# Optimization experiments

Measured on AMD Instinct MI355X. Metric: run time of the kernel, lower is better.

Reference implementation:

```python
import jax
import jax.numpy as jnp
from jax import lax

D_MODEL = 1024
BATCH = 8
SEQ = 4096
DEPTH = 4

GRID_W = 64
CTX_LEN = 256
N_HEADS = 4
D_INNER = 2 * D_MODEL
HEAD_V = D_INNER // N_HEADS
MLSTM_QK = D_MODEL
MLSTM_HEAD_QK = MLSTM_QK // N_HEADS
CONV_K = 3
GLA_KEY = D_MODEL // 2
GLA_HEAD_K = GLA_KEY // N_HEADS
GLA_RANK = 16
GLA_TAU = 16.0
RET_KEY = D_MODEL
RET_HEAD_K = RET_KEY // N_HEADS
ROPE_BASE = 10000.0
CHUNK = 64
NORM_EPS = 1e-6
NEG_INF = -1e30
MIXERS = ('mlstm', 'gla', 'retention')
MLSTM_IN = 2 * MLSTM_QK + 2 * D_INNER + 4 * N_HEADS
GLA_IN = 2 * GLA_KEY + 2 * D_INNER + 2 * GLA_RANK
RET_IN = 2 * RET_KEY + 2 * D_INNER


def rmsnorm(x, w):
    xf = x.astype(jnp.float32)
    y = xf * lax.rsqrt(jnp.mean(xf * xf, axis=-1, keepdims=True) + NORM_EPS)
    return (y * w.astype(jnp.float32)).astype(x.dtype)


def head_norm(y, w, center):
    if center:
        y = y - jnp.mean(y, axis=-1, keepdims=True)
    y = y * lax.rsqrt(jnp.mean(y * y, axis=-1, keepdims=True) + NORM_EPS)
    return y.reshape(y.shape[:2] + (-1,)) * w.astype(jnp.float32)


def flip_parts(t, n_ctx):
    return jnp.concatenate([jnp.flip(t[:, :n_ctx], axis=1), jnp.flip(t[:, n_ctx:], axis=1)], axis=1)


def to_chunks(t):
    b, l = t.shape[:2]
    return jnp.moveaxis(t.reshape((b, l // CHUNK, CHUNK) + t.shape[2:]), 1, 0)


def from_chunks(t):
    t = jnp.moveaxis(t, 0, 1)
    return t.reshape((t.shape[0], -1) + t.shape[3:])


def mlstm_scan(q, k, v, log_i, log_f):
    b_, _, h_, dk = q.shape
    dv = v.shape[-1]
    tri = jnp.tril(jnp.ones((CHUNK, CHUNK), dtype=bool))

    def step(carry, inp):
        c_st, n_st, m_st = carry
        qc, kc, vc, ic, fc = inp
        ic = ic.transpose(0, 2, 1)
        b = jnp.cumsum(fc.transpose(0, 2, 1), axis=-1)
        d = jnp.where(tri, b[..., :, None] - b[..., None, :] + ic[..., None, :], NEG_INF)
        inter = b + m_st[..., None]
        m_row = jnp.maximum(inter, jnp.max(d, axis=-1))
        s = jnp.einsum('bjhd,blhd->bhjl', qc, kc) * jnp.exp(d - m_row[..., None])
        w_inter = jnp.exp(inter - m_row)
        numer = (jnp.einsum('bhjl,blhv->bjhv', s, vc)
                 + jnp.einsum('bjhd,bhdv->bjhv', qc, c_st) * w_inter.transpose(0, 2, 1)[..., None])
        denom = jnp.sum(s, axis=-1) + jnp.einsum('bjhd,bhd->bhj', qc, n_st) * w_inter
        floor = jnp.maximum(jnp.abs(denom), jnp.exp(-m_row))
        h = numer / floor.transpose(0, 2, 1)[..., None]
        b_end = b[..., -1]
        g = b_end[..., None] - b + ic
        m_new = jnp.maximum(b_end + m_st, jnp.max(g, axis=-1))
        decay = jnp.exp(b_end + m_st - m_new)
        wk = kc * jnp.exp(g - m_new[..., None]).transpose(0, 2, 1)[..., None]
        c_new = decay[..., None, None] * c_st + jnp.einsum('blhd,blhv->bhdv', wk, vc)
        n_new = decay[..., None] * n_st + jnp.sum(wk, axis=1)
        return (c_new, n_new, m_new), h

    init = (jnp.zeros((b_, h_, dk, dv), jnp.float32),
            jnp.zeros((b_, h_, dk), jnp.float32),
            jnp.zeros((b_, h_), jnp.float32))
    _, hs = lax.scan(step, init, (to_chunks(q), to_chunks(k), to_chunks(v), to_chunks(log_i), to_chunks(log_f)))
    return from_chunks(hs)


def decay_scan(q, k, v, log_a):
    b_, _, h_, dk = q.shape
    dv = v.shape[-1]
    per_channel = log_a.shape[-1] > 1
    tri = jnp.tril(jnp.ones((CHUNK, CHUNK), dtype=bool))

    def step(s_st, inp):
        qc, kc, vc, ac = inp
        b = jnp.cumsum(ac, axis=1)
        if per_channel:
            rel = jnp.where(tri[None, :, :, None, None], b[:, :, None] - b[:, None], NEG_INF)
            s = jnp.einsum('bjhd,blhd,bjlhd->bhjl', qc, kc, jnp.exp(rel))
        else:
            rel = jnp.where(tri[None, :, :, None], b[:, :, None, :, 0] - b[:, None, :, :, 0], NEG_INF)
            s = jnp.einsum('bjhd,blhd->bhjl', qc, kc) * jnp.exp(rel).transpose(0, 3, 1, 2)
        o = jnp.einsum('bhjl,blhv->bjhv', s, vc) + jnp.einsum('bjhd,bhdv->bjhv', qc * jnp.exp(b), s_st)
        b_end = b[:, -1:]
        s_new = (jnp.exp(b_end[:, 0])[..., None] * s_st
                 + jnp.einsum('blhd,blhv->bhdv', kc * jnp.exp(b_end - b), vc))
        return s_new, o

    init = jnp.zeros((b_, h_, dk, dv), jnp.float32)
    _, os_ = lax.scan(step, init, (to_chunks(q), to_chunks(k), to_chunks(v), to_chunks(log_a)))
    return from_chunks(os_)


def bidirectional(scan_fn, n_ctx, shared, fw, bw):
    out_fw = scan_fn(*shared, *fw)
    out_bw = scan_fn(*[flip_parts(t, n_ctx) for t in shared], *[flip_parts(t, n_ctx) for t in bw])
    return out_fw + flip_parts(out_bw, n_ctx)


def axial_rope(t):
    s, dh = t.shape[1], t.shape[-1]
    quarter = dh // 4
    pos = jnp.arange(s, dtype=jnp.int32)
    row = (pos // GRID_W).astype(jnp.float32)
    col = (pos % GRID_W).astype(jnp.float32)
    inv_freq = ROPE_BASE ** (-jnp.arange(quarter, dtype=jnp.float32) / quarter)

    def rot(u, p):
        ang = p[:, None] * inv_freq[None, :]
        cos = jnp.cos(ang)[None, :, None, :]
        sin = jnp.sin(ang)[None, :, None, :]
        u1, u2 = u[..., :quarter], u[..., quarter:]
        return jnp.concatenate([u1 * cos - u2 * sin, u1 * sin + u2 * cos], axis=-1)

    return jnp.concatenate([rot(t[..., :dh // 2], row), rot(t[..., dh // 2:], col)], axis=-1)


def grid_conv(u_ctx, u_lat, conv_w, conv_b):
    b, s, ch = u_lat.shape
    n_ctx = u_ctx.shape[1]
    rows = s // GRID_W
    lat = lax.conv_general_dilated(u_lat.reshape(b, rows, GRID_W, ch), conv_w[:, :, None, :],
                                   window_strides=(1, 1), padding='SAME',
                                   dimension_numbers=('NHWC', 'HWIO', 'NHWC'),
                                   feature_group_count=ch).reshape(b, s, ch)
    w1 = conv_w[CONV_K // 2]
    pad = jnp.pad(u_ctx, ((0, 0), (CONV_K // 2, CONV_K // 2), (0, 0)))
    ctx_out = sum(pad[:, i:i + n_ctx] * w1[i] for i in range(CONV_K))
    return jnp.concatenate([ctx_out, lat], axis=1) + conv_b


def mlstm_mixer(u, n_ctx, in_w, conv_w, conv_b, gate_b, head_norm_w):
    b, l, _ = u.shape
    p = u @ in_w
    qk, v, z, gates = jnp.split(p, [2 * MLSTM_QK, 2 * MLSTM_QK + D_INNER, 2 * MLSTM_QK + 2 * D_INNER], axis=-1)
    qk = jax.nn.silu(grid_conv(qk[:, :n_ctx], qk[:, n_ctx:], conv_w, conv_b))
    q, k = jnp.split(qk, 2, axis=-1)
    q = q.reshape(b, l, N_HEADS, MLSTM_HEAD_QK).astype(jnp.float32)
    k = k.reshape(b, l, N_HEADS, MLSTM_HEAD_QK).astype(jnp.float32) * (MLSTM_HEAD_QK ** -0.5)
    v = v.reshape(b, l, N_HEADS, HEAD_V).astype(jnp.float32)
    g = gates.astype(jnp.float32) + gate_b.astype(jnp.float32)
    i_fw, f_fw, i_bw, f_bw = jnp.split(g, 4, axis=-1)
    h = bidirectional(mlstm_scan, n_ctx, (q, k, v),
                      (i_fw, jax.nn.log_sigmoid(f_fw)), (i_bw, jax.nn.log_sigmoid(f_bw)))
    h = head_norm(h, head_norm_w, center=True)
    return (h * jax.nn.silu(z.astype(jnp.float32))).astype(u.dtype)


def gla_mixer(u, n_ctx, in_w, gk_w2, gk_b, head_norm_w):
    b, l, _ = u.shape
    p = u @ in_w
    q, k, v, z, lr = jnp.split(p, [GLA_KEY, 2 * GLA_KEY, 2 * GLA_KEY + D_INNER, 2 * GLA_KEY + 2 * D_INNER], axis=-1)
    q = q.reshape(b, l, N_HEADS, GLA_HEAD_K).astype(jnp.float32) * (GLA_HEAD_K ** -0.5)
    k = k.reshape(b, l, N_HEADS, GLA_HEAD_K).astype(jnp.float32)
    v = v.reshape(b, l, N_HEADS, HEAD_V).astype(jnp.float32)
    lr_fw, lr_bw = jnp.split(lr, 2, axis=-1)

    def log_alpha(code, w2, bias):
        pre = jnp.einsum('blr,rk->blk', code, w2).astype(jnp.float32) + bias.astype(jnp.float32)
        return (jax.nn.log_sigmoid(pre) / GLA_TAU).reshape(b, l, N_HEADS, GLA_HEAD_K)

    o = bidirectional(decay_scan, n_ctx, (q, k, v),
                      (log_alpha(lr_fw, gk_w2[0], gk_b[0]),), (log_alpha(lr_bw, gk_w2[1], gk_b[1]),))
    o = head_norm(o, head_norm_w, center=False)
    return (o * jax.nn.silu(z.astype(jnp.float32))).astype(u.dtype)


def retention_mixer(u, n_ctx, in_w, decay_logit, head_norm_w):
    b, l, _ = u.shape
    p = u @ in_w
    q, k, v, z = jnp.split(p, [RET_KEY, 2 * RET_KEY, 2 * RET_KEY + D_INNER], axis=-1)
    q = q.reshape(b, l, N_HEADS, RET_HEAD_K).astype(jnp.float32)
    k = k.reshape(b, l, N_HEADS, RET_HEAD_K).astype(jnp.float32)
    q = jnp.concatenate([q[:, :n_ctx], axial_rope(q[:, n_ctx:])], axis=1)
    k = jnp.concatenate([k[:, :n_ctx], axial_rope(k[:, n_ctx:])], axis=1) * (RET_HEAD_K ** -0.5)
    v = v.reshape(b, l, N_HEADS, HEAD_V).astype(jnp.float32)
    log_gamma = jax.nn.log_sigmoid(decay_logit.astype(jnp.float32))
    la_fw = jnp.broadcast_to(log_gamma[0][None, None, :, None], (b, l, N_HEADS, 1))
    la_bw = jnp.broadcast_to(log_gamma[1][None, None, :, None], (b, l, N_HEADS, 1))
    o = bidirectional(decay_scan, n_ctx, (q, k, v), (la_fw,), (la_bw,))
    o = head_norm(o, head_norm_w, center=True)
    return (o * jax.nn.silu(z.astype(jnp.float32))).astype(u.dtype)


def hybrid_layer(kind, ctx_h, lat_h, c, c_ctx, norm_w, ada_w, ada_b, out_w, mixer_params, last):
    n_ctx = ctx_h.shape[1]
    ada_lat = jax.nn.silu(c) @ ada_w + ada_b
    ada_ctx = jax.nn.silu(c_ctx) @ ada_w + ada_b
    sh_l, sc_l, g_l = jnp.split(ada_lat[:, None, :], 3, axis=-1)
    sh_c, sc_c, g_c = jnp.split(ada_ctx, 3, axis=-1)
    u = jnp.concatenate([rmsnorm(ctx_h, norm_w) * (1 + sc_c) + sh_c,
                         rmsnorm(lat_h, norm_w) * (1 + sc_l) + sh_l], axis=1)
    if kind == 'mlstm':
        y = mlstm_mixer(u, n_ctx, *mixer_params)
    elif kind == 'gla':
        y = gla_mixer(u, n_ctx, *mixer_params)
    else:
        y = retention_mixer(u, n_ctx, *mixer_params)
    lat_h = lat_h + g_l * (y[:, n_ctx:] @ out_w)
    if not last:
        ctx_h = ctx_h + g_c * (y[:, :n_ctx] @ out_w)
    return ctx_h, lat_h


def setup_inputs(seed: int = 0) -> dict:
    key = jax.random.key(seed)
    keys = iter(jax.random.split(key, 64))

    def rnd(shape, std):
        return std * jax.random.normal(next(keys), shape, jnp.float32)

    inputs = {
        'x': rnd((BATCH, SEQ, D_MODEL), 1.0),
        'c': rnd((BATCH, D_MODEL), 1.0),
        'ctx': rnd((BATCH, CTX_LEN, D_MODEL), 1.0),
        'c_ctx': rnd((D_MODEL,), 1.0),
    }
    for i in range(DEPTH):
        kind = MIXERS[i % len(MIXERS)]
# ... rest of the reference not shown
```

## Files before the change

### kernel.hip

```cpp
#include <hip/hip_runtime.h>
#include <hip/hip_cooperative_groups.h>
#include <cstdio>
namespace cg = cooperative_groups;

#define LAS __attribute__((address_space(3)))
#define DI __device__ __forceinline__
typedef unsigned short bf16_t;
typedef short bf16x8 __attribute__((ext_vector_type(8)));
typedef short s16x4 __attribute__((ext_vector_type(4)));
typedef float f32x4 __attribute__((ext_vector_type(4)));
typedef float f32x2 __attribute__((ext_vector_type(2)));
typedef unsigned u32x4 __attribute__((ext_vector_type(4)));
typedef unsigned u32x2 __attribute__((ext_vector_type(2)));
typedef __bf16 bfv2 __attribute__((ext_vector_type(2)));
typedef LAS unsigned char* lds_t;

constexpr int MTOK = 34816, LTOK = 4352, NCHK = 68;
constexpr size_t SZ_BIG = (size_t)MTOK * 2048 * 2;
constexpr size_t OFF_R0 = 0;
constexpr size_t OFF_RO = SZ_BIG;
constexpr size_t OFF_RQ = 2 * SZ_BIG;
constexpr size_t OFF_RK = OFF_RQ + SZ_BIG / 2;
constexpr size_t OFF_RS = OFF_RK + SZ_BIG / 2;
constexpr size_t SZ_S = (size_t)2 * 8 * 4 * 68 * 4096 * 2;
// ... 8 lines not shown
constexpr size_t OFF_SF = OFF_SR + SZ_SCAL;
constexpr size_t OFF_SK = OFF_SF + SZ_SCAL;
constexpr size_t OFF_RSUM = OFF_SK + SZ_SCAL;
constexpr size_t OFF_DECS = OFF_RSUM + SZ_SCAL;
constexpr size_t OFF_DEC = OFF_DECS + 32768;
constexpr size_t OFF_ADA = OFF_DEC + (size_t)2 * 8 * 4 * 68 * 128 * 4;
constexpr size_t OFF_OCB = OFF_ADA + (size_t)4 * 9 * 3072 * 4;
constexpr size_t OFF_TAB = OFF_OCB + (size_t)8 * 256 * 2048 * 2;
constexpr size_t OFF_BAR = OFF_TAB + 4096;
constexpr size_t OFF_STATS = OFF_BAR + 16384;
constexpr size_t WS_END = OFF_STATS + (size_t)MTOK * 4 * 8;
constexpr int LDS_BYTES = 147456;

#ifndef REP_GEMM
#define REP_GEMM 1
#endif
#ifndef REP_SCAN
#define REP_SCAN 1
#endif
#ifndef REP_P3
#define REP_P3 1
#endif
#ifndef REP_SYNC
#define REP_SYNC 0
#endif
#ifndef REP_P5D
#define REP_P5D 0
#endif
#ifndef REP_OUTD
#define REP_OUTD 0
#endif
#ifndef REP_P0
#define REP_P0 1
#endif
#ifndef REP_P1F
#define REP_P1F 1
#endif
#ifndef REP_P1
#define REP_P1 1
#endif
struct Params { const float* in[38]; float* out; unsigned char* ws; };

DI int otid() { int t = threadIdx.x; asm volatile("" : "+v"(t)); return t; }
DI int obid() { int t = blockIdx.x; asm volatile("" : "+s"(t)); return t; }
struct PP { float* out; unsigned char* ws; };
DI PP launder(const Params& p) { PP q; q.out = p.out; q.ws = p.ws; asm volatile("" : "+s"(q.out), "+s"(q.ws)); return q; }
DI PP launder(const PP& p) { PP q = p; asm volatile("" : "+s"(q.out), "+s"(q.ws)); return q; }
DI const float* tin(const PP& p, int i) { return ((const float* const*)(p.ws + OFF_TAB))[i]; }
DI float bf2f(unsigned b) { return __uint_as_float(b << 16); }
DI unsigned pack2(float a, float b) { f32x2 f = {a, b}; bfv2 r = __builtin_convertvector(f, bfv2); return __builtin_bit_cast(unsigned, r); }
DI bf16_t f2bf(float a) { return (bf16_t)(pack2(a, 0.f) & 0xffffu); }
DI float lo_f(unsigned w) { return __uint_as_float(w << 16); }
DI float hi_f(unsigned w) { return __uint_as_float(w & 0xffff0000u); }
DI float siluf(float v) { return v / (1.f + __expf(-v)); }
DI float logsig(float x) { return fminf(x, 0.f) - __logf(1.f + __expf(-fabsf(x))); }
DI int lbase(int l) { return l == 0 ? 4 : (l == 1 ? 13 : (l == 2 ? 21 : 28)); }
DI int lkind(int l) { return l == 1 ? 1 : (l == 2 ? 2 : 0); }
DI float shx(float v, int mask, int lane) { return __int_as_float(__builtin_amdgcn_ds_bpermute((lane ^ mask) << 2, __float_as_int(v))); }
DI float shup(float v, int o, int lane) { return __int_as_float(__builtin_amdgcn_ds_bpermute((lane - o) << 2, __float_as_int(v))); }
DI float wsum(float v, int lane) {
#pragma unroll
    for (int o = 32; o >= 1; o >>= 1) v += shx(v, o, lane);
    return v; }
DI const float* hrow(const PP& p, int row, int l) {
    const int b = row / LTOK, t = row - b * LTOK;
    if (l == 0) return t < 256 ? tin(p, 2) + (size_t)(b * 256 + t) * 1024 : tin(p, 0) + (size_t)(b * 4096 + t - 256) * 1024;
    return t < 256 ? (const float*)(p.ws + OFF_HCTX) + (size_t)(b * 256 + t) * 1024 : p.out + (size_t)(b * 4096 + t - 256) * 1024;
}

#define XB_TMO      128
#define XB_XCNT(j)  (256  + 64 * (j))
#define XB_XSUB(j)  (1280 + 64 * (j))
#define XB_XGEN(j)  (2304 + 64 * (j))
#define XB_TOP      3328
#define XB_TOPGEN   3392
#define XCD_BAR_WORDS 3456
#define XB_SPIN_CAP (1u << 22)
DI unsigned xb_ld(unsigned* p)              { return __hip_atomic_load(p, __ATOMIC_RELAXED, __HIP_MEMORY_SCOPE_AGENT); }
DI unsigned xb_add(unsigned* p, unsigned v) { return __hip_atomic_fetch_add(p, v, __ATOMIC_RELAXED, __HIP_MEMORY_SCOPE_AGENT); }
DI unsigned xb_xcc_id() { return (unsigned)__builtin_amdgcn_s_getreg((3 << 11) | 20) & 0xFu; }
#define XB_SPIN(cond, bar) do { unsigned _sp = 0; while (cond) { __builtin_amdgcn_s_sleep(1); \
    if ((++_sp & 255u) == 0u) { if (xb_ld(&(bar)[XB_TMO])) break; if (_sp > XB_SPIN_CAP) { atomicAdd(&(bar)[XB_TMO], 1u); break; } } } } while (0)
struct XcdBarrier { unsigned* bar; unsigned x; volatile LAS unsigned* st; };
DI XcdBarrier xcd_barrier_post(unsigned* bar, volatile LAS unsigned* st) {
    XcdBarrier b; b.bar = bar; b.x = xb_xcc_id(); b.st = st;
    if (threadIdx.x == 0) (void)xb_add(&bar[XB_XCNT(b.x)], 1u);
    return b;
}
DI void xcd_barrier_complete(unsigned* bar, unsigned x, unsigned& nloc, unsigned& nx) {
    const unsigned G = gridDim.x * gridDim.y * gridDim.z;
    unsigned sum, cnt, mine, sp = 0u;
    for (;;) {
        sum = 0u; cnt = 0u; mine = 0u;
#pragma unroll
        for (unsigned j = 0; j < 16; ++j) { const unsigned c = xb_ld(&bar[XB_XCNT(j)]); sum += c; cnt += (c > 0u) ? 1u : 0u; mine = (j == x) ? c : mine; }
        if (sum == G) break;
        __builtin_amdgcn_s_sleep(1);
        if ((++sp & 255u) == 0u) { if (xb_ld(&bar[XB_TMO])) break; if (sp > XB_SPIN_CAP) { atomicAdd(&bar[XB_TMO], 1u); break; } }
    }
    nloc = mine > 0u ? mine : 1u; nx = cnt > 0u ? cnt : 1u;
}
DI void xcd_barrier(const Params& pin, lds_t lds) {
    const PP p = launder(pin);
    XcdBarrier b; b.bar = (unsigned*)(p.ws + OFF_BAR); b.st = (volatile LAS unsigned*)(lds + LDS_BYTES - 16);
    asm volatile("s_waitcnt vmcnt(0)" ::: "memory");
    __syncthreads();
    if (threadIdx.x == 0) {
        unsigned* bar = b.bar; b.x = xb_xcc_id();
        __builtin_amdgcn_s_waitcnt(0);
        unsigned nloc = b.st[0], nx = b.st[1];
        if (nloc == 0u) { xcd_barrier_complete(bar, b.x, nloc, nx); b.st[0] = nloc; b.st[1] = nx; }
        const unsigned old = xb_add(&bar[XB_XSUB(b.x)], 1u);
        const unsigned gen = old / nloc;
        if (old + 1u == (gen + 1u) * nloc) {
            __builtin_amdgcn_fence(__ATOMIC_RELEASE, "agent");
            asm volatile("s_waitcnt vmcnt(0)" ::: "memory");
            const unsigned og = xb_add(&bar[XB_TOP], 1u);
            const unsigned tg = og / nx;
            if (og + 1u == (tg + 1u) * nx) xb_add(&bar[XB_TOPGEN], 1u);
            else XB_SPIN(xb_ld(&bar[XB_TOPGEN]) == tg, bar);
            __builtin_amdgcn_fence(__ATOMIC_ACQUIRE, "agent");
            xb_add(&bar[XB_XGEN(b.x)], 1u);
            asm volatile("s_waitcnt vmcnt(0)" ::: "memory");
        } else {
            XB_SPIN(xb_ld(&bar[XB_XGEN(b.x)]) == gen, bar);
            __builtin_amdgcn_fence(__ATOMIC_ACQUIRE, "agent");
            asm volatile("s_waitcnt vmcnt(0)" ::: "memory");
        }
    }
    __syncthreads();
}

#define MFMA16(a, b, c) __builtin_amdgcn_mfma_f32_16x16x32_bf16((a), (b), (c), 0, 0, 0)

namespace pg8 {
constexpr int BM = 256, BK = 64, HALF = 128, HTB = HALF * BK * 2, NXCD = 8, WGM = 8;
DI int lds_byte(int r, int c) { const int st = (r >> 4) * 2 + (c >> 5), rr = r & 15, cc = c & 31, ob = rr * 64 + cc * 2; return st * 1024 + (ob ^ (((ob >> 9) & 1) << 5)); }
DI void stage_rc(int b, int& R, int& C) { const int st = b / 1024, sb = b % 1024, swz = sb ^ (((sb >> 9) & 1) << 5); R = (st >> 1) * 16 + swz / 64; C = (st & 1) * 32 + (swz % 64) / 2; }
DI int perm32(int rho) { const int n = rho >> 4, i = rho & 15; return 8 * (i >> 2) + 4 * n + (i & 3); }
struct Unit { int pm, pn; };
struct Gemm { const bf16_t* A; const bf16_t* Bt; int M, N, K; };
struct StaticOrder {
    int nM, nN, nwg, G, c;
    DI void init(int M, int N, int G_, int c_) { nM = M / BM; nN = N / BM; nwg = nM * nN; G = G_; c = c_; }
    DI bool next(int i, Unit& u) const {
        const long L = (long)i * G + c; if (L >= nwg) return false;
        int wgid = (int)L; { const int q = nwg / NXCD, r = nwg % NXCD, xcd = wgid % NXCD, off = wgid / NXCD; wgid = (xcd < r ? xcd * (q + 1) : r * (q + 1) + (xcd - r) * q) + off; }
        const int nig = WGM * nN, gid = wgid / nig, fm = gid * WGM, gsz = (nM - fm) < WGM ? (nM - fm) : WGM;
        u.pm = fm + ((wgid % nig) % gsz); u.pn = (wgid % nig) / gsz; return true;
    }
};

template <class Epi>
DI void gemm_phase(lds_t lds, const Gemm g, const StaticOrder& S, const Epi& E) {
    const int tid = otid(), wid = __builtin_amdgcn_readfirstlane(tid >> 6), lane = tid & 63, wr = wid >> 2, wc = wid & 3, fr = lane & 15, fq = lane >> 4;
    const int K = g.K, nt = K / BK;
    unsigned voffA[2], voffB[2];
#pragma unroll
    for (int i = 0; i < 2; ++i) { int R, C; stage_rc(tid * 16 + i * 8192, R, C); const int Rb = Epi::PERM ? ((R & ~31) + perm32(R & 31)) : R;
        voffA[i] = (unsigned)(R * K + C) * 2u; voffB[i] = (unsigned)(Rb * K + C) * 2u; }
    const size_t kstep = (size_t)(BK * 2);
    const size_t hstep = (size_t)HALF * K * 2;
    const size_t tstep = 2 * hstep;
    const unsigned ldsw = (unsigned)wid * 1024u;
    const int aoff = lds_byte(wr * 64 + fr, fq * 8), boff = lds_byte(wc * 32 + fr, fq * 8);
#define PG8_SA(b, h) (((b) * 2 + (h)) * HTB)
#define PG8_SB(b, h) ((4 + (b) * 2 + (h)) * HTB)
#define PG8_STAGE(bufoff, gbase, voff) do { _Pragma("unroll") for (int _i = 0; _i < 2; ++_i) \
        __builtin_amdgcn_global_load_lds((const unsigned*)((const char*)(gbase) + (voff)[_i]), (LAS unsigned*)(lds + (bufoff) + ldsw + _i * 8192), 16, 0, 0); } while (0)
#define PG8_LDA(dst, b, h) do { _Pragma("unroll") for (int m = 0; m < 4; ++m) _Pragma("unroll") for (int k = 0; k < 2; ++k) dst[m][k] = *(const LAS bf16x8*)(lds + PG8_SA(b, h) + aoff + m * 2048 + k * 1024); } while (0)
#define PG8_LDB(dst, b, h) do { _Pragma("unroll") for (int n = 0; n < 2; ++n) _Pragma("unroll") for (int k = 0; k < 2; ++k) dst[n][k] = *(const LAS bf16x8*)(lds + PG8_SB(b, h) + boff + n * 2048 + k * 1024); } while (0)
#define PG8_MMA(ai, bj, At, Bt) do { __builtin_amdgcn_s_setprio(1); _Pragma("unroll") for (int m = 0; m < 4; ++m) _Pragma("unroll") for (int n = 0; n < 2; ++n) _Pragma("unroll") for (int k = 0; k < 2; ++k) \
        acc[ai][bj][m][n] = __builtin_amdgcn_mfma_f32_16x16x32_bf16(Bt[n][k], At[m][k], acc[ai][bj][m][n], 0, 0, 0); __builtin_amdgcn_s_setprio(0); } while (0)
#define PG8_WAIT_V(n) asm volatile("s_waitcnt vmcnt(" #n ")" ::: "memory")
#define PG8_WAIT_L(n) asm volatile("s_waitcnt lgkmcnt(" #n ")" ::: "memory")
#define PG8_BAR __builtin_amdgcn_s_barrier()
#define PG8_SCHED __builtin_amdgcn_sched_barrier(0)
    Unit cur, nxt; int ui = 0;
    if (!S.next(0, cur)) return;
    f32x4 acc[2][2][4][2];
#pragma unroll
    for (int a = 0; a < 2; ++a)
#pragma unroll
        for (int b = 0; b < 2; ++b)
#pragma unroll
            for (int m = 0; m < 4; ++m)
#pragma unroll
                for (int n = 0; n < 2; ++n) acc[a][b][m][n] = (f32x4){0.f, 0.f, 0.f, 0.f};
    bf16x8 At[4][2], B0[2][2], B1[2][2];
    const char* cA = (const char*)g.A + (size_t)cur.pm * tstep; const char* cB = (const char*)g.Bt + (size_t)cur.pn * tstep;
    PG8_STAGE(PG8_SB(0, 0), cB, voffB); PG8_STAGE(PG8_SA(0, 0), cA, voffA); PG8_STAGE(PG8_SB(0, 1), cB + hstep, voffB); PG8_STAGE(PG8_SA(0, 1), cA + hstep, voffA);
    if (wr == 1) PG8_BAR;
    PG8_WAIT_V(4); PG8_BAR;
    PG8_STAGE(PG8_SB(1, 0), cB + kstep, voffB); PG8_STAGE(PG8_SA(1, 0), cA + kstep, voffA); PG8_STAGE(PG8_SB(1, 1), cB + hstep + kstep, voffB);
    PG8_WAIT_V(6); PG8_BAR;
    for (;;) {
        const bool has_next = S.next(ui + 1, nxt);
        const char* nA = has_next ? (const char*)g.A + (size_t)nxt.pm * tstep : cA; const char* nB = has_next ? (const char*)g.Bt + (size_t)nxt.pn * tstep : cB;
        for (int t = 0; t < nt; t += 2) {
            const bool last = (t == nt - 2);
            const char* a1 = cA + (size_t)(t + 1) * kstep;
            const char* a2 = last ? nA : cA + (size_t)(t + 2) * kstep; const char* b2 = last ? nB : cB + (size_t)(t + 2) * kstep;
// ... 458 lines not shown
                    for (int t = 0; t < 2; ++t) { const int ll = 32 * cbp + 16 * t + fr; const float cl = fC[dd * 64 + ll];
#pragma unroll
                        for (int i = 0; i < 4; ++i) { const int j = 16 * rb + 4 * fq + i; const bool ok = dd == 0 ? (ll <= j) : (ll >= j);
                            const float a = t == 0 ? a0[i] : a1[i];
                            const float v = ok ? (kind == 1 ? a : a * __expf(fA[dd * 64 + j] + cl)) : 0.f;
                            const bf16_t hb = f2bf(v); St[j * 64 + ll] = hb; rs[i] += bf2f(hb); } }
                    if (kind == 0) {
#pragma unroll
                        for (int i = 0; i < 4; ++i) { float s = rs[i]; s += shx(s, 1, lane); s += shx(s, 2, lane); s += shx(s, 4, lane); s += shx(s, 8, lane);
                            if (fr == 0) rsl[(dd * 2 + cbp) * 64 + 16 * rb + 4 * fq + i] = s; }
                    }
                }
            }
            if (kind != 1) {
#pragma unroll
                for (int i = 0; i < 4; ++i) { const int pi = tid + 512 * i, j = pi >> 5, d8 = pi & 31;
                    *(u32x4*)(Qs + (size_t)(row0 + j) * 1024 + h * 256 + d8 * 8) = *(const LAS u32x4*)(Qt + j * QSTR + d8 * 16); }
            } else {
#pragma unroll
                for (int i = 0; i < 2; ++i) { const int pi = tid + 512 * i, j = pi >> 4, d8 = pi & 15;
                    *(u32x4*)(Qs + (size_t)pass * MTOK * 512 + (size_t)(row0 + j) * 512 + h * 128 + d8 * 8) = *(const LAS u32x4*)(Qt + j * QSTR + d8 * 16); }
            }
            {
                lds_t Ksrc = kind == 1 ? Kh : Kt;
                bf16_t* KTt = KTg + (size_t)((kind == 1 ? ((pass * 8 + b) * 4 + h) : (b * 4 + h)) * 68 + c) * (DK * 64);
#pragma unroll
                for (int i = 0; i < DK / 64; ++i) { const int pi = tid + 512 * i, d = pi >> 3, l8 = pi & 7;
                    unsigned x[8];
#pragma unroll
                    for (int e = 0; e < 8; ++e) x[e] = *(const LAS bf16_t*)(Ksrc + (l8 * 8 + e) * QSTR + d * 2);
                    u32x4 w; w.x = x[0] | (x[1] << 16); w.y = x[2] | (x[3] << 16); w.z = x[4] | (x[5] << 16); w.w = x[6] | (x[7] << 16);
                    *(u32x4*)(KTt + d * 64 + l8 * 8) = w; }
            }
            __syncthreads();
            if (kind == 0 && tid < 128) { const int dir = tid >> 6, jj = tid & 63;
                RSUM[(size_t)((dir * 8 + b) * 4 + h) * LTOK + c * 64 + jj] = rsl[(dir * 2) * 64 + jj] + rsl[(dir * 2 + 1) * 64 + jj]; }
        }
    }
}

template <int DK>
struct ScanState { f32x4 st[DK / 16]; float nreg; };

template <int DK>
DI void scan_steps(const Params& pin, lds_t lds, int kind, int item, int s_lo, int s_hi, ScanState<DK>& S) {
    const PP p = launder(pin);
    constexpr int QSTR = DK * 2 + 16, NT = DK / 16;
    const int tid = otid(), wid = tid >> 6, lane = tid & 63, fr = lane & 15, fq = lane >> 4;
    const int xcd = item & 7, slot = item >> 3, bh = xcd * 4 + (slot >> 3), sub = slot & 7, dir = sub >> 2, vs = sub & 3, b = bh >> 2, h = bh & 3;
    lds_t Ql = lds, KTl = lds + 64 * QSTR, VTl = KTl + DK * 144, Sl = VTl + 128 * 144;
    LAS float* misc = (LAS float*)(Sl + 64 * 144);
    LAS float* rl = misc; LAS float* rsl = misc + 64; LAS float* fll = misc + 128; LAS float* qnl = misc + 192; LAS float* decl = misc + 256;
    LAS float* nl = misc + 384;
    const bf16_t* Qg = (const bf16_t*)(p.ws + OFF_RQ) + (kind == 1 ? (size_t)dir * MTOK * 512 : 0);
    const int ldq = kind == 1 ? 512 : 1024;
    const bf16_t* KTg = (const bf16_t*)(p.ws + OFF_RK); const bf16_t* VT = (const bf16_t*)(p.ws + OFF_R0); const bf16_t* Sg = (const bf16_t*)(p.ws + OFF_RS);
    const float* SR = (const float*)(p.ws + OFF_SR); const float* SF = (const float*)(p.ws + OFF_SF); const float* SK = (const float*)(p.ws + OFF_SK);
    const float* RSUM = (const float*)(p.ws + OFF_RSUM); const float* DECS = (const float*)(p.ws + OFF_DECS); const float* DEC = (const float*)(p.ws + OFF_DEC);
    bf16_t* Og = (bf16_t*)(p.ws + OFF_RO); bf16_t* OCB = (bf16_t*)(p.ws + OFF_OCB);
    const int dbh = (dir * 8 + b) * 4 + h;
    u32x4 pq[DK / 64], pk[DK / 64], pv[2], ps; float pks = 1.f;
    float prq[DK / 64], prs = 0.f, pfl = 1.f, pdec = 1.f, pdsc = 1.f;
#pragma unroll
    for (int i = 0; i < DK / 64; ++i) prq[i] = 1.f;
    const int l8 = tid & 7;
    const unsigned voffO = (unsigned)(fr * 2048 + 16 * wid + 4 * fq) * 2u;
    const unsigned voffF = (unsigned)tid * 4u, voffR = (unsigned)(tid / (DK / 8)) * 4u;
    const unsigned voffQ = (unsigned)((tid / (DK / 8)) * ldq + (tid % (DK / 8)) * 8) * 2u, voffT = (unsigned)tid * 16u, voffV = (unsigned)((tid >> 3) * MTOK + l8 * 8) * 2u;
    const __amdgpu_buffer_rsrc_t rs_ws = __builtin_amdgcn_make_buffer_rsrc((void*)p.ws, (short)0, (int)WS_END, 0x00020000);
    const unsigned qdir_ = (unsigned)OFF_RQ + (kind == 1 ? (unsigned)dir * (unsigned)(MTOK * 512 * 2) : 0u);
#define SCAN_ISSUE(sn) do { \
        const int c_ = chunk_of(dir, (sn)), row0_ = b * LTOK + c_ * 64; const unsigned sidx4_ = (unsigned)(dbh * LTOK + c_ * 64) * 4u; \
        const unsigned qs_ = qdir_ + (unsigned)(row0_ * ldq + h * DK) * 2u; \
        _Pragma("unroll") for (int i = 0; i < DK / 64; ++i) pq[i] = __builtin_amdgcn_raw_buffer_load_b128(rs_ws, voffQ, qs_ + (unsigned)(i * (4096 / DK) * ldq * 2), 0); \
        const unsigned ks_ = (unsigned)OFF_RK + (unsigned)(((kind == 1 ? dbh : (b * 4 + h)) * 68 + c_) * (DK * 64)) * 2u; \
        _Pragma("unroll") for (int i = 0; i < DK / 64; ++i) pk[i] = __builtin_amdgcn_raw_buffer_load_b128(rs_ws, voffT, ks_ + (unsigned)(i * 8192), 0); \
        if (kind != 1 && tid < 64) pks = __builtin_bit_cast(float, __builtin_amdgcn_raw_buffer_load_b32(rs_ws, voffF, (unsigned)OFF_SK + sidx4_, 0)); \
        const unsigned vs_ = (unsigned)OFF_R0 + (unsigned)((h * 512 + vs * 128) * MTOK + row0_) * 2u; \
        _Pragma("unroll") for (int i = 0; i < 2; ++i) pv[i] = __builtin_amdgcn_raw_buffer_load_b128(rs_ws, voffV, vs_ + (unsigned)(i * 64 * MTOK * 2), 0); \
        ps = __builtin_amdgcn_raw_buffer_load_b128(rs_ws, voffT, (unsigned)OFF_RS + (unsigned)((dbh * 68 + c_) * 4096) * 2u, 0); \
        if (kind != 1) { _Pragma("unroll") for (int i = 0; i < DK / 64; ++i) prq[i] = __builtin_bit_cast(float, __builtin_amdgcn_raw_buffer_load_b32(rs_ws, voffR, (unsigned)OFF_SR + sidx4_ + (unsigned)(i * (4096 / DK) * 4), 0)); } \
        if (kind == 0 && tid < 64) { prs = __builtin_bit_cast(float, __builtin_amdgcn_raw_buffer_load_b32(rs_ws, voffF, (unsigned)OFF_RSUM + sidx4_, 0)); \
                                     pfl = __builtin_bit_cast(float, __builtin_amdgcn_raw_buffer_load_b32(rs_ws, voffF, (unsigned)OFF_SF + sidx4_, 0)); } \
        if (kind == 1 && tid < 128) pdec = __builtin_bit_cast(float, __builtin_amdgcn_raw_buffer_load_b32(rs_ws, voffF, (unsigned)OFF_DEC + (unsigned)((dbh * 68 + c_) * 128) * 4u, 0)); \
        if (kind != 1) pdsc = DECS[dbh * 68 + c_]; \
    } while (0)
    SCAN_ISSUE(s_lo);
    for (int s = s_lo; s < s_hi; ++s) {
        const int c = chunk_of(dir, s), row0 = b * LTOK + c * 64, par = s & 1;
        {
#pragma unroll
            for (int i = 0; i < DK / 64; ++i) { const int pi = tid + 512 * i, j = pi / (DK / 8), d8 = pi % (DK / 8);
                u32x4 v = pq[i];
                if (kind != 1) { const float r = prq[i]; v.x = pack2(lo_f(v.x) * r, hi_f(v.x) * r); v.y = pack2(lo_f(v.y) * r, hi_f(v.y) * r); v.z = pack2(lo_f(v.z) * r, hi_f(v.z) * r); v.w = pack2(lo_f(v.w) * r, hi_f(v.w) * r); }
                *(LAS u32x4*)(Ql + j * QSTR + d8 * 16) = v; }
#pragma unroll
            for (int i = 0; i < DK / 64; ++i) { const int pi = tid + 512 * i, d = pi >> 3;
                *(LAS u32x4*)(KTl + d * 144 + l8 * 16) = pk[i]; }
#pragma unroll
            for (int i = 0; i < 2; ++i) { const int pi = tid + 512 * i, vr = pi >> 3; *(LAS u32x4*)(VTl + vr * 144 + l8 * 16) = pv[i]; }
            *(LAS u32x4*)(Sl + (tid >> 3) * 144 + l8 * 16) = ps;
            if (kind == 0 && tid < 64) { rsl[tid] = prs; fll[tid] = pfl; }
            if (kind != 1 && tid < 64) rl[tid] = pks;
            if (kind == 1 && tid < 128) decl[tid] = pdec;
        }
        const float dsc = pdsc;
        __syncthreads();
        u32x2 oo[4];
        if (s >= 36) {
#pragma unroll
            for (int rb = 0; rb < 4; ++rb) oo[rb] = __builtin_amdgcn_raw_buffer_load_b64(rs_ws, voffO, (unsigned)OFF_RO + (unsigned)((row0 + 16 * rb) * 2048 + h * 512 + vs * 128) * 2u, 0); }
        if (s + 1 < s_hi) SCAN_ISSUE(s + 1);
        if (kind == 0) {
            { const int j = tid >> 3, part = tid & 7; float a = 0.f;
#pragma unroll
              for (int q = 0; q < 4; ++q) { const u32x4 v = *(const LAS u32x4*)(Ql + j * QSTR + (part * 32 + q * 8) * 2);
                  const f32x4 n0 = *(const LAS f32x4*)(nl + par * 256 + part * 32 + q * 8), n1 = *(const LAS f32x4*)(nl + par * 256 + part * 32 + q * 8 + 4);
                  a += lo_f(v.x) * n0[0] + hi_f(v.x) * n0[1] + lo_f(v.y) * n0[2] + hi_f(v.y) * n0[3] + lo_f(v.z) * n1[0] + hi_f(v.z) * n1[1] + lo_f(v.w) * n1[2] + hi_f(v.w) * n1[3]; }
              a += shx(a, 1, lane); a += shx(a, 2, lane); a += shx(a, 4, lane);
              if (part == 0) qnl[j] = a; }
            if (tid < DK) { float sum = 0.f;
#pragma unroll
                for (int q = 0; q < 8; ++q) { const u32x4 v = *(const LAS u32x4*)(KTl + tid * 144 + q * 16);
                    const f32x4 c0 = *(const LAS f32x4*)(rl + q * 8), c1 = *(const LAS f32x4*)(rl + q * 8 + 4);
                    sum += lo_f(v.x) * c0[0] + hi_f(v.x) * c0[1] + lo_f(v.y) * c0[2] + hi_f(v.y) * c0[3] + lo_f(v.z) * c1[0] + hi_f(v.z) * c1[1] + lo_f(v.w) * c1[2] + hi_f(v.w) * c1[3]; }
                S.nreg = dsc * S.nreg + sum; nl[(par ^ 1) * 256 + tid] = S.nreg; }
            __syncthreads();
        }
        f32x4 ax[4];
#pragma unroll
        for (int rb = 0; rb < 4; ++rb) ax[rb] = (f32x4){0.f, 0.f, 0.f, 0.f};
        u32x4 fa[2][4];
#define SCAN_LOADQ(slot, kk_) do { _Pragma("unroll") for (int rb = 0; rb < 4; ++rb) { \
            const u32x2 q0_ = *(const LAS u32x2*)(Ql + (16 * rb + fr) * QSTR + (32 * (kk_) + 4 * fq) * 2); \
            const u32x2 q1_ = *(const LAS u32x2*)(Ql + (16 * rb + fr) * QSTR + (32 * (kk_) + 16 + 4 * fq) * 2); \
            fa[slot][rb] = (u32x4){q0_.x, q0_.y, q1_.x, q1_.y}; } } while (0)
#define SCAN_LOADS(slot, ks_) do { _Pragma("unroll") for (int rb = 0; rb < 4; ++rb) \
            fa[slot][rb] = *(const LAS u32x4*)(Sl + (16 * rb + fr) * 144 + (ks_) * 64 + fq * 16); } while (0)
#define SCAN_LOADK(slot, tp_) do { _Pragma("unroll") for (int q_ = 0; q_ < 4; ++q_) \
            fa[slot][q_] = *(const LAS u32x4*)(KTl + (16 * (2 * (tp_) + (q_ >> 1)) + fr) * 144 + (q_ & 1) * 64 + fq * 16); } while (0)
        constexpr int NKK = DK / 32;
        SCAN_LOADQ(0, 0);
#pragma unroll
        for (int kk = 0; kk < NKK; ++kk) {
            if (kk + 1 < NKK) SCAN_LOADQ((kk + 1) & 1, kk + 1); else SCAN_LOADS((kk + 1) & 1, 0);
            __builtin_amdgcn_sched_barrier(0);
            u32x4 sw; sw.x = pack2(S.st[2 * kk][0], S.st[2 * kk][1]); sw.y = pack2(S.st[2 * kk][2], S.st[2 * kk][3]);
            sw.z = pack2(S.st[2 * kk + 1][0], S.st[2 * kk + 1][1]); sw.w = pack2(S.st[2 * kk + 1][2], S.st[2 * kk + 1][3]);
            const bf16x8 sf = __builtin_bit_cast(bf16x8, sw);
#pragma unroll
            for (int rb = 0; rb < 4; ++rb) ax[rb] = MFMA16(sf, __builtin_bit_cast(bf16x8, fa[kk & 1][rb]), ax[rb]);
            __builtin_amdgcn_sched_barrier(0);
        }
        bf16x8 bv[2];
#pragma unroll
        for (int ks = 0; ks < 2; ++ks) bv[ks] = *(const LAS bf16x8*)(VTl + (16 * wid + fr) * 144 + ks * 64 + fq * 16);
        SCAN_LOADS((NKK + 1) & 1, 1);
        __builtin_amdgcn_sched_barrier(0);
#pragma unroll
        for (int rb = 0; rb < 4; ++rb) ax[rb] = MFMA16(bv[0], __builtin_bit_cast(bf16x8, fa[NKK & 1][rb]), ax[rb]);
        __builtin_amdgcn_sched_barrier(0);
        SCAN_LOADK(NKK & 1, 0);
        __builtin_amdgcn_sched_barrier(0);
#pragma unroll
        for (int rb = 0; rb < 4; ++rb) ax[rb] = MFMA16(bv[1], __builtin_bit_cast(bf16x8, fa[(NKK + 1) & 1][rb]), ax[rb]);
        __builtin_amdgcn_sched_barrier(0);
        const bool to_cb = (dir == 1) && (s < 4);
#pragma unroll
        for (int rb = 0; rb < 4; ++rb) { const int j = 16 * rb + fr;
            f32x4 v = ax[rb];
            if (kind == 0) { const float den = rsl[j] + qnl[j]; const float inv = 1.f / fmaxf(fabsf(den), fll[j]); v = v * inv; }
            const unsigned dsto = (to_cb ? (unsigned)OFF_OCB + (unsigned)((b * 256 + c * 64 + 16 * rb) * 2048) * 2u : (unsigned)OFF_RO + (unsigned)((row0 + 16 * rb) * 2048) * 2u) + (unsigned)(h * 512 + vs * 128) * 2u;
            if (s >= 36) { const u32x2 o = oo[rb]; v[0] += lo_f(o.x); v[1] += hi_f(o.x); v[2] += lo_f(o.y); v[3] += hi_f(o.y); }
            u32x2 w; w.x = pack2(v[0], v[1]); w.y = pack2(v[2], v[3]); __builtin_amdgcn_raw_buffer_store_b64(w, rs_ws, voffO, dsto, 0); }
        bf16x8 bvs[2];
#pragma unroll
        for (int ks = 0; ks < 2; ++ks) {
            if (kind != 1) { const f32x4 c0 = *(const LAS f32x4*)(rl + 32 * ks + 8 * fq), c1 = *(const LAS f32x4*)(rl + 32 * ks + 8 * fq + 4);
                const u32x4 v = __builtin_bit_cast(u32x4, bv[ks]); u32x4 w;
                w.x = pack2(lo_f(v.x) * c0[0], hi_f(v.x) * c0[1]); w.y = pack2(lo_f(v.y) * c0[2], hi_f(v.y) * c0[3]);
                w.z = pack2(lo_f(v.z) * c1[0], hi_f(v.z) * c1[1]); w.w = pack2(lo_f(v.w) * c1[2], hi_f(v.w) * c1[3]);
                bvs[ks] = __builtin_bit_cast(bf16x8, w); }
            else bvs[ks] = bv[ks];
        }
        __builtin_amdgcn_sched_barrier(0);
        constexpr int NTP = NT / 2;
#pragma unroll
        for (int tp = 0; tp < NTP; ++tp) {
            const int cur = (NKK + tp) & 1;
            if (tp + 1 < NTP) SCAN_LOADK(cur ^ 1, tp + 1);
            __builtin_amdgcn_sched_barrier(0);
#pragma unroll
            for (int u = 0; u < 2; ++u) { const int t = 2 * tp + u;
                f32x4 d4 = {dsc, dsc, dsc, dsc};
                if (kind == 1) d4 = *(const LAS f32x4*)(decl + 16 * t + 4 * fq);
                f32x4 stv = S.st[t] * d4;
                stv = MFMA16(__builtin_bit_cast(bf16x8, fa[cur][2 * u]), bvs[0], stv);
                stv = MFMA16(__builtin_bit_cast(bf16x8, fa[cur][2 * u + 1]), bvs[1], stv);
                S.st[t] = stv; }
            __builtin_amdgcn_sched_barrier(0);
        }
#undef SCAN_LOADQ
#undef SCAN_LOADS
#undef SCAN_LOADK
        __syncthreads();
    }
}

template <int DK>
DI void phase_scan(const Params& p, lds_t lds, int kind) {
    const int G = gridDim.x, nround = (256 + G - 1) / G;
    for (int rd = 0; rd < nround; ++rd) {
        const int item = rd * G + blockIdx.x; const bool valid = item < 256;
        ScanState<DK> S;
#pragma unroll
        for (int t = 0; t < DK / 16; ++t) S.st[t] = (f32x4){0.f, 0.f, 0.f, 0.f};
        S.nreg = 0.f;
        if (valid) {
            LAS float* nl = (LAS float*)(lds + 64 * (DK * 2 + 16) + DK * 144 + 128 * 144 + 64 * 144) + 384;
            nl[otid()] = 0.f;
            __syncthreads();
            scan_steps<DK>(p, lds, kind, item, 0, 36, S);
        }
        xcd_barrier(p, lds);
// ... 64 lines not shown
        f32x4 xa[4], xb[4]; float sa = 0.f, sb = 0.f;
#pragma unroll
        for (int i = 0; i < 4; ++i) { xa[i] = *(const f32x4*)(hpa + lane * 4 + 256 * i); xb[i] = *(const f32x4*)(hpb + lane * 4 + 256 * i); }
#pragma unroll
        for (int i = 0; i < 4; ++i) { sa += xa[i][0] * xa[i][0] + xa[i][1] * xa[i][1] + xa[i][2] * xa[i][2] + xa[i][3] * xa[i][3]; sb += xb[i][0] * xb[i][0] + xb[i][1] * xb[i][1] + xb[i][2] * xb[i][2] + xb[i][3] * xb[i][3]; }
        sa = wsum(sa, lane); sb = wsum(sb, lane);
        const float ra = rsqrtf(sa * (1.f / 1024.f) + 1e-6f), rb = rsqrtf(sb * (1.f / 1024.f) + 1e-6f);
#pragma unroll
        for (int i = 0; i < 4; ++i) { *(f32x4*)(hpa + lane * 4 + 256 * i) = xa[i] * ra * nw4[i]; if (hb) *(f32x4*)(hpb + lane * 4 + 256 * i) = xb[i] * rb * nw4[i]; }
    }
}

__global__ void __launch_bounds__(512, 2) fwd_megakernel(Params p) {
    extern __shared__ __attribute__((aligned(16))) unsigned char shm[];
    lds_t lds = (lds_t)shm;
    cg::grid_group grid = cg::this_grid();
    const int G = gridDim.x, bid = blockIdx.x;
    volatile LAS unsigned* xst = (volatile LAS unsigned*)(lds + LDS_BYTES - 16);
    if (threadIdx.x == 0) { xst[0] = 0u; xst[1] = 0u; }
    __syncthreads();
    (void)xcd_barrier_post((unsigned*)(p.ws + OFF_BAR), xst);
    for (int rep = 0; rep < REP_P0; ++rep) phase0(p, lds);
    grid.sync();
    for (int l = 0; l < 4; ++l) {
        const int kind = lkind(l);
        const int nqk = kind == 1 ? 1024 : 2048;
        for (int rep = 0; rep < REP_P1F; ++rep) phase_p1(p, lds, l, true);
        xcd_barrier(p, lds);
        {
            if (kind == 0) { for (int it = bid; it < 32; it += G) mlstm_chain(p, lds, it >> 2, it & 3); }
            const PP q = launder(p); const bf16_t* WT = (const bf16_t*)(q.ws + OFF_WT);
            pg8::Gemm g{(const bf16_t*)(q.ws + OFF_RQ), WT, MTOK, nqk, 1024};
            pg8::StaticOrder S; S.init(g.M, g.N, G, bid);
            pg8::EpiBf16 E{(bf16_t*)(q.ws + OFF_RO), nqk};
            for (int rep = 0; rep < REP_GEMM; ++rep) pg8::gemm_phase(lds, g, S, E);
        }
        {
            const PP q = launder(p); const bf16_t* WT = (const bf16_t*)(q.ws + OFF_WT);
            pg8::Gemm g{WT + (size_t)nqk * 1024, (const bf16_t*)(q.ws + OFF_RQ), 2048, MTOK, 1024};
            pg8::StaticOrder S; S.init(g.M, g.N, G, (bid + G - (kind == 1 ? 128 : 64) % G) % G);
            pg8::EpiBf16 E{(bf16_t*)(q.ws + OFF_R0), MTOK};
            for (int rep = 0; rep < REP_GEMM; ++rep) pg8::gemm_phase(lds, g, S, E);
        }
        xcd_barrier(p, lds);
        for (int rep = 0; rep < REP_P3; ++rep) { if (kind == 0) phase_p3<256, 0>(p, lds, l); else if (kind == 1) phase_p3<128, 1>(p, lds, l); else phase_p3<256, 2>(p, lds, l); }
        xcd_barrier(p, lds);
        for (int rep = 0; rep < REP_SCAN; ++rep) { if (rep) xcd_barrier(p, lds); if (kind == 1) phase_scan<128>(p, lds, kind); else phase_scan<256>(p, lds, kind); }
        xcd_barrier(p, lds);
        for (int rep = 0; rep < REP_P1; ++rep) phase_p1(p, lds, l, false);
        xcd_barrier(p, lds);
        {
            const PP q = launder(p); const bf16_t* WT = (const bf16_t*)(q.ws + OFF_WT);
            pg8::Gemm g{(const bf16_t*)(q.ws + OFF_RQ), WT + (size_t)(nqk + 2048) * 1024, MTOK, 2048, 1024};
            pg8::StaticOrder S; S.init(g.M, g.N, G, bid);
#ifdef FUSE_GATE
            pg8::EpiGate E{(bf16_t*)(q.ws + OFF_RO), (const bf16_t*)(q.ws + OFF_OCB), (const f32x2*)(q.ws + OFF_STATS), tin(q, lbase(l) + (kind == 0 ? 7 : (kind == 1 ? 6 : 5)))};
            pg8::gemm_phase(lds, g, S, E);
        }
        xcd_barrier(p, lds);
#else
            pg8::EpiBf16 E{(bf16_t*)(q.ws + OFF_R0), 2048};
            pg8::gemm_phase(lds, g, S, E);
        }
        xcd_barrier(p, lds);
        for (int rep = 0; rep < REP_P5D; ++rep) phase_p5(p, l, true);
        phase_p5(p, l, false);
        xcd_barrier(p, lds);
#endif
        {
            const PP q = launder(p);
            pg8::Gemm g{(const bf16_t*)(q.ws + OFF_RO), (const bf16_t*)(q.ws + OFF_WO), MTOK, 1024, 2048};
            pg8::StaticOrder S; S.init(g.M, g.N, G, bid);
            { pg8::EpiNull E0{(float*)(q.ws + OFF_STATS)}; for (int rep = 0; rep < REP_OUTD; ++rep) pg8::gemm_phase(lds, g, S, E0); }
            pg8::EpiRes E{q.out, (float*)(q.ws + OFF_HCTX), (const float*)(q.ws + OFF_ADA) + (size_t)l * 9 * 3072, l == 3 ? 1 : 0, l == 0 ? tin(q, 0) : nullptr, l == 0 ? tin(q, 2) : nullptr};
            pg8::gemm_phase(lds, g, S, E);
        }
        xcd_barrier(p, lds);
    }
    for (int rep = 0; rep < REP_SYNC; ++rep) xcd_barrier(p, lds);
    phase_final(p);
}

extern "C" void kernel_launch(void* const* d_in, const int* in_sizes, int n_in, void* d_out, int out_size, void* d_ws, size_t ws_size, hipStream_t stream) {
    static int grid = 0;
    if (grid == 0) {
        if (n_in != 38 || ws_size < WS_END) { fprintf(stderr, "kernel_launch: unexpected n_in %d or ws_size %zu (< %zu)\n", n_in, ws_size, (size_t)WS_END); grid = -1; return; }
        int dev = 0, cus = 0, per_cu = 0;
        hipGetDevice(&dev);
        hipDeviceGetAttribute(&cus, hipDeviceAttributeMultiprocessorCount, dev);
        if (hipFuncSetAttribute((const void*)fwd_megakernel, hipFuncAttributeMaxDynamicSharedMemorySize, LDS_BYTES) != hipSuccess) { fprintf(stderr, "hipFuncSetAttribute failed\n"); grid = -1; return; }
        hipOccupancyMaxActiveBlocksPerMultiprocessor(&per_cu, (const void*)fwd_megakernel, 512, LDS_BYTES);
        if (per_cu < 1) per_cu = 1;
        (void)hipGetLastError();
        grid = cus * per_cu;
        if (grid > 256) grid = 256;
    }
    if (grid < 0) return;
    (void)hipMemsetAsync((unsigned char*)d_ws + OFF_BAR, 0, 16384, stream);
    Params p{};
    for (int i = 0; i < 38; ++i) p.in[i] = (const float*)d_in[i];
    p.out = (float*)d_out; p.ws = (unsigned char*)d_ws;
    void* args[] = {&p};
    hipError_t e = hipLaunchCooperativeKernel((const void*)fwd_megakernel, dim3(grid), dim3(512), args, LDS_BYTES, stream);
    if (e != hipSuccess) fprintf(stderr, "cooperative launch failed: %s (grid %d)\n", hipGetErrorString(e), grid);
}
```

Measured before the change: 6.291 ms.

## Skip context-row tiles in last layer GEMMs and apply q scaling post-MFMA

In the final layer, the gate and output-projection GEMMs now cover only latent-token row tiles (128 of 136 M tiles), skipping the context prefix, whose output is never used after the last layer. In the scan, the per-row q scaling moves from a bf16 repack of Q before staging into LDS to a multiply on the MFMA accumulator. The normaliser state and key-weight vectors are kept in bf16 and reduced with fdot2 instructions, and a division becomes rcp. Storing the normaliser state in bf16 and scaling after accumulation change numerics slightly.

```diff
diff --git a/kernel.hip b/kernel.hip
--- a/kernel.hip
+++ b/kernel.hip
@@ -84,6 +84,7 @@
 DI bf16_t f2bf(float a) { return (bf16_t)(pack2(a, 0.f) & 0xffffu); }
 DI float lo_f(unsigned w) { return __uint_as_float(w << 16); }
 DI float hi_f(unsigned w) { return __uint_as_float(w & 0xffff0000u); }
+DI float dot2(unsigned a, unsigned b, float c) { return __builtin_amdgcn_fdot2_f32_bf16(__builtin_bit_cast(bfv2, a), __builtin_bit_cast(bfv2, b), c, false); }
 DI float siluf(float v) { return v / (1.f + __expf(-v)); }
 DI float logsig(float x) { return fminf(x, 0.f) - __logf(1.f + __expf(-fabsf(x))); }
 DI int lbase(int l) { return l == 0 ? 4 : (l == 1 ? 13 : (l == 2 ? 21 : 28)); }
@@ -173,13 +174,13 @@
 struct Unit { int pm, pn; };
 struct Gemm { const bf16_t* A; const bf16_t* Bt; int M, N, K; };
 struct StaticOrder {
-    int nM, nN, nwg, G, c;
-    DI void init(int M, int N, int G_, int c_) { nM = M / BM; nN = N / BM; nwg = nM * nN; G = G_; c = c_; }
+    int nM, nN, nwg, G, c, skipctx;
+    DI void init(int M, int N, int G_, int c_, int skipctx_ = 0) { skipctx = skipctx_; nM = skipctx_ ? 128 : M / BM; nN = N / BM; nwg = nM * nN; G = G_; c = c_; }
     DI bool next(int i, Unit& u) const {
         const long L = (long)i * G + c; if (L >= nwg) return false;
         int wgid = (int)L; { const int q = nwg / NXCD, r = nwg % NXCD, xcd = wgid % NXCD, off = wgid / NXCD; wgid = (xcd < r ? xcd * (q + 1) : r * (q + 1) + (xcd - r) * q) + off; }
         const int nig = WGM * nN, gid = wgid / nig, fm = gid * WGM, gsz = (nM - fm) < WGM ? (nM - fm) : WGM;
-        u.pm = fm + ((wgid % nig) % gsz); u.pn = (wgid % nig) / gsz; return true;
+        u.pm = fm + ((wgid % nig) % gsz); u.pn = (wgid % nig) / gsz; if (skipctx) u.pm += u.pm / 16 + 1; return true;
     }
 };
 
@@ -744,6 +745,7 @@
     LAS float* misc = (LAS float*)(Sl + 64 * 144);
     LAS float* rl = misc; LAS float* rsl = misc + 64; LAS float* fll = misc + 128; LAS float* qnl = misc + 192; LAS float* decl = misc + 256;
     LAS float* nl = misc + 384;
+    LAS float* rrl = misc + 896;
     const bf16_t* Qg = (const bf16_t*)(p.ws + OFF_RQ) + (kind == 1 ? (size_t)dir * MTOK * 512 : 0);
     const int ldq = kind == 1 ? 512 : 1024;
     const bf16_t* KTg = (const bf16_t*)(p.ws + OFF_RK); const bf16_t* VT = (const bf16_t*)(p.ws + OFF_R0); const bf16_t* Sg = (const bf16_t*)(p.ws + OFF_RS);
@@ -752,9 +754,7 @@
     bf16_t* Og = (bf16_t*)(p.ws + OFF_RO); bf16_t* OCB = (bf16_t*)(p.ws + OFF_OCB);
     const int dbh = (dir * 8 + b) * 4 + h;
     u32x4 pq[DK / 64], pk[DK / 64], pv[2], ps; float pks = 1.f;
-    float prq[DK / 64], prs = 0.f, pfl = 1.f, pdec = 1.f, pdsc = 1.f;
-#pragma unroll
-    for (int i = 0; i < DK / 64; ++i) prq[i] = 1.f;
+    float pr = 1.f, prs = 0.f, pfl = 1.f, pdec = 1.f, pdsc = 1.f;
     const int l8 = tid & 7;
     const unsigned voffO = (unsigned)(fr * 2048 + 16 * wid + 4 * fq) * 2u;
     const unsigned voffF = (unsigned)tid * 4u, voffR = (unsigned)(tid / (DK / 8)) * 4u;
@@ -771,7 +771,7 @@
         const unsigned vs_ = (unsigned)OFF_R0 + (unsigned)((h * 512 + vs * 128) * MTOK + row0_) * 2u; \
         _Pragma("unroll") for (int i = 0; i < 2; ++i) pv[i] = __builtin_amdgcn_raw_buffer_load_b128(rs_ws, voffV, vs_ + (unsigned)(i * 64 * MTOK * 2), 0); \
         ps = __builtin_amdgcn_raw_buffer_load_b128(rs_ws, voffT, (unsigned)OFF_RS + (unsigned)((dbh * 68 + c_) * 4096) * 2u, 0); \
-        if (kind != 1) { _Pragma("unroll") for (int i = 0; i < DK / 64; ++i) prq[i] = __builtin_bit_cast(float, __builtin_amdgcn_raw_buffer_load_b32(rs_ws, voffR, (unsigned)OFF_SR + sidx4_ + (unsigned)(i * (4096 / DK) * 4), 0)); } \
+        if (kind != 1 && tid < 64) pr = __builtin_bit_cast(float, __builtin_amdgcn_raw_buffer_load_b32(rs_ws, voffF, (unsigned)OFF_SR + sidx4_, 0)); \
         if (kind == 0 && tid < 64) { prs = __builtin_bit_cast(float, __builtin_amdgcn_raw_buffer_load_b32(rs_ws, voffF, (unsigned)OFF_RSUM + sidx4_, 0)); \
                                      pfl = __builtin_bit_cast(float, __builtin_amdgcn_raw_buffer_load_b32(rs_ws, voffF, (unsigned)OFF_SF + sidx4_, 0)); } \
         if (kind == 1 && tid < 128) pdec = __builtin_bit_cast(float, __builtin_amdgcn_raw_buffer_load_b32(rs_ws, voffF, (unsigned)OFF_DEC + (unsigned)((dbh * 68 + c_) * 128) * 4u, 0)); \
@@ -783,9 +783,7 @@
         {
 #pragma unroll
             for (int i = 0; i < DK / 64; ++i) { const int pi = tid + 512 * i, j = pi / (DK / 8), d8 = pi % (DK / 8);
-                u32x4 v = pq[i];
-                if (kind != 1) { const float r = prq[i]; v.x = pack2(lo_f(v.x) * r, hi_f(v.x) * r); v.y = pack2(lo_f(v.y) * r, hi_f(v.y) * r); v.z = pack2(lo_f(v.z) * r, hi_f(v.z) * r); v.w = pack2(lo_f(v.w) * r, hi_f(v.w) * r); }
-                *(LAS u32x4*)(Ql + j * QSTR + d8 * 16) = v; }
+                *(LAS u32x4*)(Ql + j * QSTR + d8 * 16) = pq[i]; }
 #pragma unroll
             for (int i = 0; i < DK / 64; ++i) { const int pi = tid + 512 * i, d = pi >> 3;
                 *(LAS u32x4*)(KTl + d * 144 + l8 * 16) = pk[i]; }
@@ -793,7 +791,8 @@
             for (int i = 0; i < 2; ++i) { const int pi = tid + 512 * i, vr = pi >> 3; *(LAS u32x4*)(VTl + vr * 144 + l8 * 16) = pv[i]; }
             *(LAS u32x4*)(Sl + (tid >> 3) * 144 + l8 * 16) = ps;
             if (kind == 0 && tid < 64) { rsl[tid] = prs; fll[tid] = pfl; }
-            if (kind != 1 && tid < 64) rl[tid] = pks;
+            if (kind != 1 && tid < 64) { rl[tid] = pks; rrl[tid] = pr; }
+            if (kind == 0 && tid < 64) ((LAS bf16_t*)decl)[tid] = f2bf(pks);
             if (kind == 1 && tid < 128) decl[tid] = pdec;
         }
         const float dsc = pdsc;
@@ -804,19 +803,20 @@
             for (int rb = 0; rb < 4; ++rb) oo[rb] = __builtin_amdgcn_raw_buffer_load_b64(rs_ws, voffO, (unsigned)OFF_RO + (unsigned)((row0 + 16 * rb) * 2048 + h * 512 + vs * 128) * 2u, 0); }
         if (s + 1 < s_hi) SCAN_ISSUE(s + 1);
         if (kind == 0) {
+            LAS unsigned char* nlb = (LAS unsigned char*)nl;
             { const int j = tid >> 3, part = tid & 7; float a = 0.f;
 #pragma unroll
               for (int q = 0; q < 4; ++q) { const u32x4 v = *(const LAS u32x4*)(Ql + j * QSTR + (part * 32 + q * 8) * 2);
-                  const f32x4 n0 = *(const LAS f32x4*)(nl + par * 256 + part * 32 + q * 8), n1 = *(const LAS f32x4*)(nl + par * 256 + part * 32 + q * 8 + 4);
-                  a += lo_f(v.x) * n0[0] + hi_f(v.x) * n0[1] + lo_f(v.y) * n0[2] + hi_f(v.y) * n0[3] + lo_f(v.z) * n1[0] + hi_f(v.z) * n1[1] + lo_f(v.w) * n1[2] + hi_f(v.w) * n1[3]; }
+                  const u32x4 nn = *(const LAS u32x4*)(nlb + par * 512 + (part * 32 + q * 8) * 2);
+                  a = dot2(v.x, nn.x, a); a = dot2(v.y, nn.y, a); a = dot2(v.z, nn.z, a); a = dot2(v.w, nn.w, a); }
               a += shx(a, 1, lane); a += shx(a, 2, lane); a += shx(a, 4, lane);
               if (part == 0) qnl[j] = a; }
             if (tid < DK) { float sum = 0.f;
 #pragma unroll
                 for (int q = 0; q < 8; ++q) { const u32x4 v = *(const LAS u32x4*)(KTl + tid * 144 + q * 16);
-                    const f32x4 c0 = *(const LAS f32x4*)(rl + q * 8), c1 = *(const LAS f32x4*)(rl + q * 8 + 4);
-                    sum += lo_f(v.x) * c0[0] + hi_f(v.x) * c0[1] + lo_f(v.y) * c0[2] + hi_f(v.y) * c0[3] + lo_f(v.z) * c1[0] + hi_f(v.z) * c1[1] + lo_f(v.w) * c1[2] + hi_f(v.w) * c1[3]; }
-                S.nreg = dsc * S.nreg + sum; nl[(par ^ 1) * 256 + tid] = S.nreg; }
+                    const u32x4 kk = *(const LAS u32x4*)((LAS unsigned char*)decl + q * 16);
+                    sum = dot2(v.x, kk.x, sum); sum = dot2(v.y, kk.y, sum); sum = dot2(v.z, kk.z, sum); sum = dot2(v.w, kk.w, sum); }
+                S.nreg = dsc * S.nreg + sum; *(LAS bf16_t*)(nlb + (par ^ 1) * 512 + tid * 2) = f2bf(S.nreg); }
             __syncthreads();
         }
         f32x4 ax[4];
@@ -848,7 +848,14 @@
 #pragma unroll
         for (int ks = 0; ks < 2; ++ks) bv[ks] = *(const LAS bf16x8*)(VTl + (16 * wid + fr) * 144 + ks * 64 + fq * 16);
         SCAN_LOADS((NKK + 1) & 1, 1);
+        float rj[4] = {1.f, 1.f, 1.f, 1.f};
+        if (kind != 1) {
+#pragma unroll
+            for (int rb = 0; rb < 4; ++rb) rj[rb] = rrl[16 * rb + fr]; }
         __builtin_amdgcn_sched_barrier(0);
+        if (kind != 1) {
+#pragma unroll
+            for (int rb = 0; rb < 4; ++rb) ax[rb] = ax[rb] * rj[rb]; }
 #pragma unroll
         for (int rb = 0; rb < 4; ++rb) ax[rb] = MFMA16(bv[0], __builtin_bit_cast(bf16x8, fa[NKK & 1][rb]), ax[rb]);
         __builtin_amdgcn_sched_barrier(0);
@@ -861,7 +868,7 @@
 #pragma unroll
         for (int rb = 0; rb < 4; ++rb) { const int j = 16 * rb + fr;
             f32x4 v = ax[rb];
-            if (kind == 0) { const float den = rsl[j] + qnl[j]; const float inv = 1.f / fmaxf(fabsf(den), fll[j]); v = v * inv; }
+            { if (kind == 0) { const float den = rsl[j] + rj[rb] * qnl[j]; const float inv = __builtin_amdgcn_rcpf(fmaxf(fabsf(den), fll[j])); v = v * inv; } }
             const unsigned dsto = (to_cb ? (unsigned)OFF_OCB + (unsigned)((b * 256 + c * 64 + 16 * rb) * 2048) * 2u : (unsigned)OFF_RO + (unsigned)((row0 + 16 * rb) * 2048) * 2u) + (unsigned)(h * 512 + vs * 128) * 2u;
             if (s >= 36) { const u32x2 o = oo[rb]; v[0] += lo_f(o.x); v[1] += hi_f(o.x); v[2] += lo_f(o.y); v[3] += hi_f(o.y); }
             u32x2 w; w.x = pack2(v[0], v[1]); w.y = pack2(v[2], v[3]); __builtin_amdgcn_raw_buffer_store_b64(w, rs_ws, voffO, dsto, 0); }
@@ -1032,7 +1039,7 @@
         {
             const PP q = launder(p); const bf16_t* WT = (const bf16_t*)(q.ws + OFF_WT);
             pg8::Gemm g{(const bf16_t*)(q.ws + OFF_RQ), WT + (size_t)(nqk + 2048) * 1024, MTOK, 2048, 1024};
-            pg8::StaticOrder S; S.init(g.M, g.N, G, bid);
+            pg8::StaticOrder S; S.init(g.M, g.N, G, bid, l == 3 ? 1 : 0);
 #ifdef FUSE_GATE
             pg8::EpiGate E{(bf16_t*)(q.ws + OFF_RO), (const bf16_t*)(q.ws + OFF_OCB), (const f32x2*)(q.ws + OFF_STATS), tin(q, lbase(l) + (kind == 0 ? 7 : (kind == 1 ? 6 : 5)))};
             pg8::gemm_phase(lds, g, S, E);
@@ -1050,7 +1057,7 @@
         {
             const PP q = launder(p);
             pg8::Gemm g{(const bf16_t*)(q.ws + OFF_RO), (const bf16_t*)(q.ws + OFF_WO), MTOK, 1024, 2048};
-            pg8::StaticOrder S; S.init(g.M, g.N, G, bid);
+            pg8::StaticOrder S; S.init(g.M, g.N, G, bid, l == 3 ? 1 : 0);
             { pg8::EpiNull E0{(float*)(q.ws + OFF_STATS)}; for (int rep = 0; rep < REP_OUTD; ++rep) pg8::gemm_phase(lds, g, S, E0); }
             pg8::EpiRes E{q.out, (float*)(q.ws + OFF_HCTX), (const float*)(q.ws + OFF_ADA) + (size_t)l * 9 * 3072, l == 3 ? 1 : 0, l == 0 ? tin(q, 0) : nullptr, l == 0 ? tin(q, 2) : nullptr};
             pg8::gemm_phase(lds, g, S, E);
```

After: 6.091 ms. -3.2%, faster.
